# Kernel tuning notes

Measured on AMD Instinct MI355X. Metric: run time of the kernel, lower is better.

The kernel has to match this reference:

```python
import math
import jax, jax.numpy as jnp
from jax import lax

D_MODEL = 1024
BATCH = 8
SEQ = 4096
DEPTH = 2

N_BRANCH = 4
BRANCH_WIDTH = D_MODEL // 2
CONV_WIDTH = 4
RMS_EPS = 1e-6
SSD_HEADDIM = 64
SSD_HEADS = BRANCH_WIDTH // SSD_HEADDIM
SSD_GROUPS = 2
SSD_HPG = SSD_HEADS // SSD_GROUPS
SSD_STATE = 64
SSD_CHUNK = 128
SSD_XBC = BRANCH_WIDTH + 2 * SSD_GROUPS * SSD_STATE
GLA_HEADS = 4
GLA_DK = BRANCH_WIDTH // (2 * GLA_HEADS)
GLA_DV = BRANCH_WIDTH // GLA_HEADS
GLA_LOWRANK = 16
GLA_TAU = 16.0
GLA_CHUNK = 64
LRU_BLOCKS = 8
LRU_BLOCK = BRANCH_WIDTH // LRU_BLOCKS
LRU_C = 8.0
RWKV_HEAD = 64
RWKV_HEADS = BRANCH_WIDTH // RWKV_HEAD
RWKV_W_LORA = 32
RWKV_A_LORA = 32
RWKV_V_LORA = 32
RWKV_G_LORA = 96
RWKV_GN_EPS = 64e-5
RWKV_SIZES = (BRANCH_WIDTH, BRANCH_WIDTH, BRANCH_WIDTH, RWKV_W_LORA, RWKV_A_LORA, RWKV_G_LORA)
RWKV_IN = sum(RWKV_SIZES)
IN_SIZES = (BRANCH_WIDTH, SSD_XBC, SSD_HEADS,
            GLA_HEADS * GLA_DK, GLA_HEADS * GLA_DK, BRANCH_WIDTH, BRANCH_WIDTH, GLA_LOWRANK,
            BRANCH_WIDTH, BRANCH_WIDTH,
            RWKV_IN,
            N_BRANCH * D_MODEL)
N_IN = sum(IN_SIZES)
FFN_HIDDEN = -(-8 * D_MODEL // (3 * 256)) * 256


def _split(t, sizes):
    out = []
    start = 0
    for n in sizes:
        out.append(t[..., start:start + n])
        start += n
    return out


def _rms_stat(x):
    x = x.astype(jnp.float32)
    return x * lax.rsqrt(jnp.mean(x * x, axis=-1, keepdims=True) + RMS_EPS)


def _rms(x, g):
    return _rms_stat(x) * g.astype(jnp.float32)


def _shift(t):
    return jnp.pad(t, ((0, 0), (1, 0), (0, 0)))[:, :-1]


def _causal_dwconv(x, w, b):
    ch = x.shape[-1]
    y = lax.conv_general_dilated(x, w[:, None, :].astype(x.dtype), window_strides=(1,),
                                 padding=[(w.shape[0] - 1, 0)],
                                 dimension_numbers=('NWC', 'WIO', 'NWC'),
                                 feature_group_count=ch)
    return y + b.astype(y.dtype)


def _to_chunks(t, c):
    b, s = t.shape[:2]
    return jnp.moveaxis(t.reshape(b, s // c, c, *t.shape[2:]), 1, 0)


def _from_chunks(t):
    nc, b, c = t.shape[:3]
    return jnp.moveaxis(t, 0, 1).reshape(b, nc * c, *t.shape[3:])


def _ssd_chunked(xh, dt, a, bm, cm):
    c = SSD_CHUNK
    bsz = xh.shape[0]
    mask = jnp.tril(jnp.ones((c, c), bool))[None, :, :, None, None]

    def step(state, inp):
        xc, dtc, bc, cc = inp
        cum = jnp.cumsum(dtc * a, axis=1)
        seg = jnp.where(mask, cum[:, :, None] - cum[:, None, :], -jnp.inf)
        w = jnp.einsum('btgn,bsgn->btsg', cc, bc)[..., None] * jnp.exp(seg) * dtc[:, None]
        y = jnp.einsum('btsgr,bsgrp->btgrp', w, xc)
        y = y + jnp.einsum('btgn,bgrpn->btgrp', cc, state) * jnp.exp(cum)[..., None]
        decay = jnp.exp(cum[:, -1:] - cum) * dtc
        state = state * jnp.exp(cum[:, -1])[..., None, None] + jnp.einsum('bsgr,bsgn,bsgrp->bgrpn', decay, bc, xc)
        return state, y

    init = jnp.zeros((bsz, SSD_GROUPS, SSD_HPG, SSD_HEADDIM, SSD_STATE), jnp.float32)
    _, ys = lax.scan(step, init, (_to_chunks(xh, c), _to_chunks(dt, c), _to_chunks(bm, c), _to_chunks(cm, c)))
    return _from_chunks(ys)


def _ssd_mixer(z, xbc, dt_raw, conv_w, conv_b, dt_bias, a_log, d_skip, norm_g):
    bsz, seq, _ = z.shape
    f32 = jnp.float32
    xbc = jax.nn.silu(_causal_dwconv(xbc, conv_w, conv_b).astype(f32))
    xs, bm, cm = _split(xbc, (BRANCH_WIDTH, SSD_GROUPS * SSD_STATE, SSD_GROUPS * SSD_STATE))
    xh = xs.reshape(bsz, seq, SSD_GROUPS, SSD_HPG, SSD_HEADDIM)
    bm = bm.reshape(bsz, seq, SSD_GROUPS, SSD_STATE)
    cm = cm.reshape(bsz, seq, SSD_GROUPS, SSD_STATE)
    dt = jax.nn.softplus(dt_raw.astype(f32) + dt_bias.astype(f32)).reshape(bsz, seq, SSD_GROUPS, SSD_HPG)
    a = -jnp.exp(a_log.astype(f32)).reshape(SSD_GROUPS, SSD_HPG)
    y = _ssd_chunked(xh, dt, a, bm, cm) + d_skip.astype(f32).reshape(SSD_GROUPS, SSD_HPG, 1) * xh
    y = y.reshape(bsz, seq, BRANCH_WIDTH) * jax.nn.silu(z.astype(f32))
    y = _rms_stat(y.reshape(bsz, seq, SSD_GROUPS, BRANCH_WIDTH // SSD_GROUPS)).reshape(bsz, seq, BRANCH_WIDTH)
    return y * norm_g.astype(f32)


def _gla_chunked(q, k, v, log_a):
    c = GLA_CHUNK
    bsz = q.shape[0]
    mask = jnp.tril(jnp.ones((c, c), bool))

    def step(state, inp):
        qc, kc, vc, gc = inp
        b = jnp.cumsum(gc, axis=1)
        ref = b[:, c // 2:c // 2 + 1]
        att = jnp.einsum('bthd,bshd->bhts', qc * jnp.exp(b - ref), kc * jnp.exp(ref - b))
        att = jnp.where(mask, att, 0.0)
        y = jnp.einsum('bhts,bshv->bthv', att, vc) + jnp.einsum('bthd,bhdv->bthv', qc * jnp.exp(b), state)
        b_last = b[:, -1]
        state = state * jnp.exp(b_last)[..., None] + jnp.einsum('bshd,bshv->bhdv', kc * jnp.exp(b_last[:, None] - b), vc)
        return state, y

    init = jnp.zeros((bsz, GLA_HEADS, GLA_DK, GLA_DV), jnp.float32)
    _, ys = lax.scan(step, init, (_to_chunks(q, c), _to_chunks(k, c), _to_chunks(v, c), _to_chunks(log_a, c)))
    return _from_chunks(ys)


def _gla_mixer(q, k, v, r, a_lo, alpha_w, alpha_b, norm_g):
    bsz, seq, _ = q.shape
    f32 = jnp.float32
    q = q.astype(f32).reshape(bsz, seq, GLA_HEADS, GLA_DK) * (GLA_DK ** -0.5)
    k = k.astype(f32).reshape(bsz, seq, GLA_HEADS, GLA_DK)
    v = v.astype(f32).reshape(bsz, seq, GLA_HEADS, GLA_DV)
    log_a = jax.nn.log_sigmoid(a_lo.astype(f32) @ alpha_w.astype(f32) + alpha_b.astype(f32)) / GLA_TAU
    log_a = log_a.reshape(bsz, seq, GLA_HEADS, GLA_DK)
    o = _rms_stat(_gla_chunked(q, k, v, log_a)) * norm_g.astype(f32)
    return o.reshape(bsz, seq, BRANCH_WIDTH) * jax.nn.silu(r.astype(f32))


def _linear_combine(left, right):
    a_l, b_l = left
    a_r, b_r = right
    return (a_l * a_r, a_r * b_l + b_r)


def _rglru_mixer(xb, gate, conv_w, conv_b, wa, ba, wx, bx, lam):
    bsz, seq, _ = xb.shape
    f32 = jnp.float32
    xb = _causal_dwconv(xb, conv_w, conv_b).astype(f32)
    blk = xb.reshape(bsz, seq, LRU_BLOCKS, LRU_BLOCK)
    r = jax.nn.sigmoid(jnp.einsum('bshi,hij->bshj', blk, wa.astype(f32)).reshape(bsz, seq, BRANCH_WIDTH) + ba.astype(f32))
    i = jax.nn.sigmoid(jnp.einsum('bshi,hij->bshj', blk, wx.astype(f32)).reshape(bsz, seq, BRANCH_WIDTH) + bx.astype(f32))
    log_a = -LRU_C * r * jax.nn.softplus(-lam.astype(f32))
    a = jnp.exp(log_a)
    u = jnp.sqrt(-jnp.expm1(2.0 * log_a)) * (i * xb)
    _, hs = lax.associative_scan(_linear_combine, (a, u), axis=1)
    return hs * jax.nn.gelu(gate.astype(f32), approximate=True)


def _rwkv7_scan(r, w, k, v, aa, bb):
    bsz, seq, nh, n = r.shape

    def step(state, inp):
        r_t, w_t, k_t, v_t, a_t, b_t = inp
        sa = jnp.einsum('bhij,bhj->bhi', state, a_t)
        state = state * w_t[:, :, None, :] + sa[..., None] * b_t[:, :, None, :] + v_t[..., None] * k_t[:, :, None, :]
        return state, jnp.einsum('bhij,bhj->bhi', state, r_t)

    init = jnp.zeros((bsz, nh, n, n), jnp.float32)
    xs = (jnp.moveaxis(r, 1, 0), jnp.moveaxis(w, 1, 0), jnp.moveaxis(k, 1, 0),
          jnp.moveaxis(v, 1, 0), jnp.moveaxis(aa, 1, 0), jnp.moveaxis(bb, 1, 0))
    _, ys = lax.scan(step, init, xs)
    return jnp.moveaxis(ys, 0, 1)


def _rwkv7_mixer(p, vres_lo, v_first, mu, w0, w_w2, a0, a_w2, v0, v_w2, g_w2, k_k, k_a, r_k, ln_g, ln_b):
    bsz, seq, _ = p.shape
    f32 = jnp.float32
    hd = (bsz, seq, RWKV_HEADS, RWKV_HEAD)
    p = p.astype(f32)
    p = p + (_shift(p) - p) * mu.astype(f32)
    r, k, v, w_lo, a_lo, g_lo = _split(p, RWKV_SIZES)
    w_log = -jax.nn.softplus(-(w0.astype(f32) + jnp.tanh(w_lo) @ w_w2.astype(f32))) - 0.5
    decay = jnp.exp(-jnp.exp(w_log))
    if v_first is None:
        v_first = v
    else:
        v = v + (v_first - v) * jax.nn.sigmoid(v0.astype(f32) + vres_lo.astype(f32) @ v_w2.astype(f32))
    a = jax.nn.sigmoid(a0.astype(f32) + a_lo @ a_w2.astype(f32))
    g = jax.nn.sigmoid(g_lo) @ g_w2.astype(f32)
    kk = (k * k_k.astype(f32)).reshape(hd)
    kk = kk / jnp.maximum(jnp.linalg.norm(kk, axis=-1, keepdims=True), 1e-12)
    k = k * (1.0 + (a - 1.0) * k_a.astype(f32))
    rh, kh, vh = r.reshape(hd), k.reshape(hd), v.reshape(hd)
    y = _rwkv7_scan(rh, decay.reshape(hd), kh, vh, -kk, kk * a.reshape(hd))
    mean = jnp.mean(y, axis=-1, keepdims=True)
    var = jnp.mean(jnp.square(y - mean), axis=-1, keepdims=True)
    y = ((y - mean) * lax.rsqrt(var + RWKV_GN_EPS)).reshape(bsz, seq, BRANCH_WIDTH) * ln_g.astype(f32) + ln_b.astype(f32)
    bonus = jnp.sum(rh * kh * r_k.astype(f32), axis=-1, keepdims=True) * vh
    y = y + bonus.reshape(bsz, seq, BRANCH_WIDTH)
    return y * g, v_first


def setup_inputs(seed: int = 0) -> dict:
    key = jax.random.key(seed)
    ks = iter(jax.random.split(key, 64))
    L = DEPTH
    D = D_MODEL
    W = BRANCH_WIDTH
    f32 = jnp.float32

    def nrm(shape, scale):
        return jax.random.normal(next(ks), shape, f32) * scale

# ... rest of the reference not shown
```

## Files before the change

kernel.hip:

```cpp
#include <hip/hip_runtime.h>
#include <hip/hip_cooperative_groups.h>
#include <cstdio>
namespace cg = cooperative_groups;

#define LAS __attribute__((address_space(3)))
typedef unsigned short bf16_t;
typedef short bf16x8 __attribute__((ext_vector_type(8)));
typedef float f32x4 __attribute__((ext_vector_type(4)));
typedef unsigned u32x4 __attribute__((ext_vector_type(4)));
typedef unsigned u32x2 __attribute__((ext_vector_type(2)));

constexpr int NB = 8, SEQ = 4096, T = NB * SEQ, DM = 1024, NIN = 9656, FH = 2816, LDP = 5376;
constexpr int BM = 256, BK = 64, HALF = 128, HTB = HALF * BK * 2, STAGE_BYTES = 8 * HTB, NXCD = 8, WGM = 8;
constexpr int LDS_BYTES = 144 * 1024;
constexpr bool DRY_SKIP_SCAN = false;
constexpr bool GLA_SPLIT = true;
constexpr int DRY_MASK = 15;
constexpr int REP_GEMM = 1, REP_SCAN = 0, REP_SYNC = 1, REP_CONV = 1, REP_NORM = 1;
constexpr size_t MiB = 1u << 20;
constexpr size_t WB_R = 0, WB_2 = 7 * MiB, WB_G = WB_2 + 15 * MiB / 2, WB_B = WB_G + 8 * MiB, WB_O = WB_B + 4 * MiB, WB_F = WB_O + 2 * MiB, WB_D = WB_F + 11 * MiB;
constexpr size_t OFF_Z = 45 * MiB, OFF_H = 46 * MiB, OFF_P = 110 * MiB, OFF_SM = 446 * MiB, OFF_VF = 478 * MiB, OFF_BAR = 510 * MiB, OFF_BON = 510 * MiB + 65536, WS_END = OFF_BON + MiB;
constexpr int PC_Z = 0, PC_XBC = 512, PC_GQ = 1280, PC_GK = 1536, PC_GV = 1792, PC_GR = 2304, PC_LX = 2816, PC_LG = 3328, PC_RR = 3840, PC_RK = 4352, PC_RV = 4864;
constexpr int PC_MERGED = 1280, PC_O = 4352;

// ... 246 lines not shown
        if (s < 64) return 0.f;
        if (s < 224) return win[(size_t)k * NIN + 5400 + (s - 64)];
        return 0.f;
    } else if (spec == 1) {
        const int col = n < 1280 ? n : (n < 2816 ? n + 8 : n + 24); return win[(size_t)k * NIN + col];
    } else if (spec == 2) {
        const int pn = n >> 8, ct = n & 255, bj = ct >> 7, wc = (ct >> 5) & 3, nn = (ct >> 4) & 1, r16 = ct & 15;
        return win[(size_t)k * NIN + 5560 + (2 * bj + nn) * 1024 + pn * 64 + wc * 16 + r16];
    } else if (spec == 3) {
        const int kb = n >> 10, d = n & 1023; return p.in[zo + I_WBR][(((size_t)L * 4 + kb) * 512 + k) * 1024 + d];
    } else if (spec == 4) {
        return p.in[zo + I_WOUT][((size_t)L * 1024 + k) * 1024 + n];
    } else if (spec == 5) {
        const int pn = n >> 8, ct = n & 255;
        return ct < 128 ? p.in[zo + I_FG][((size_t)L * 1024 + k) * FH + pn * 128 + ct] : p.in[zo + I_FU][((size_t)L * 1024 + k) * FH + pn * 128 + ct - 128];
    } else {
        return p.in[zo + I_FD][((size_t)L * FH + k) * 1024 + n];
    }
}
__device__ void convert_weights(const Params& p, int L, LAS float* lf, int tile0, int tile1, int ordG, int ordC) {
    int zo = 0; asm volatile("" : "+s"(zo));
    int tid_ = threadIdx.x; asm volatile("" : "+v"(tid_));
    const int tid = tid_;
    for (int tile = tile0 + ordC; tile < tile1; tile += ordG) {
        int spec, tl = tile, ktiles; size_t dofs; int K;
        if (tl < 448) { spec = 0; ktiles = 16; dofs = WB_R; K = 1024; }
        else if ((tl -= 448) < 960) { spec = 1; ktiles = 16; dofs = WB_2; K = 1024; }
        else if ((tl -= 960) < 1024) { spec = 2; ktiles = 16; dofs = WB_G; K = 1024; }
        else if ((tl -= 1024) < 512) { spec = 3; ktiles = 8; dofs = WB_B; K = 512; }
        else if ((tl -= 512) < 256) { spec = 4; ktiles = 16; dofs = WB_O; K = 1024; }
        else if ((tl -= 256) < 1408) { spec = 5; ktiles = 16; dofs = WB_F; K = 1024; }
        else { tl -= 1408; spec = 6; ktiles = 44; dofs = WB_D; K = FH; }
        const int n0 = (tl / ktiles) * 64, k0 = (tl % ktiles) * 64;
        bf16_t* dst = (bf16_t*)(p.ws + dofs);
#pragma unroll
        for (int i = 0; i < 8; ++i) { const int idx = tid + i * 512, kk = idx >> 6, nn = idx & 63; lf[kk * 65 + nn] = wval(p, zo, L, spec, n0 + nn, k0 + kk); }
        __syncthreads();
#pragma unroll
        for (int i = 0; i < 4; ++i) { const int idx = tid + i * 512, nn = idx >> 5, k2 = (idx & 31) * 2;
            *(unsigned*)(dst + (size_t)(n0 + nn) * K + k0 + k2) = cvt_pk_bf16(lf[k2 * 65 + nn], lf[(k2 + 1) * 65 + nn]); }
        __syncthreads();
    }
}

template <int DT>
__device__ void resnorm(const float* xin, const void* delta, int ldd, const float* gd, float* xout, const float* gn, bf16_t* H) {
    int tid_ = threadIdx.x; asm volatile("" : "+v"(tid_));
    const int wid = tid_ >> 6, lane = tid_ & 63;
    const int stride = gridDim.x * 8;
    int row = blockIdx.x * 8 + wid;
    f32x4 gdv[4], gnv[4];
#pragma unroll
    for (int j = 0; j < 4; ++j) { gdv[j] = (DT != 0) ? *(const f32x4*)(gd + (j * 64 + lane) * 4) : (f32x4){0.f, 0.f, 0.f, 0.f}; gnv[j] = gn ? *(const f32x4*)(gn + (j * 64 + lane) * 4) : (f32x4){0.f, 0.f, 0.f, 0.f}; }
    f32x4 nx[4], nd[4]; u32x2 nb[4];
#define RN_LOAD(r_) do { _Pragma("unroll") for (int j = 0; j < 4; ++j) { nx[j] = *(const f32x4*)(xin + (size_t)(r_) * DM + (j * 64 + lane) * 4); \
        if (DT == 1) nb[j] = *(const u32x2*)((const bf16_t*)delta + (size_t)(r_) * ldd + (j * 64 + lane) * 4); \
        if (DT == 2) nd[j] = *(const f32x4*)((const float*)delta + (size_t)(r_) * ldd + (j * 64 + lane) * 4); } } while (0)
    if (row < T) RN_LOAD(row);
    while (row < T) {
        f32x4 xv[4], dv[4];
#pragma unroll
        for (int j = 0; j < 4; ++j) { xv[j] = nx[j]; if (DT == 1) dv[j] = (f32x4){bflo(nb[j].x), bfhi(nb[j].x), bflo(nb[j].y), bfhi(nb[j].y)}; if (DT == 2) dv[j] = nd[j]; }
        const int nrow = row + stride;
        if (nrow < T) RN_LOAD(nrow);
        if (DT != 0) {
            float ss = 0.f;
#pragma unroll
            for (int j = 0; j < 4; ++j) ss += dv[j][0] * dv[j][0] + dv[j][1] * dv[j][1] + dv[j][2] * dv[j][2] + dv[j][3] * dv[j][3];
            ss = red64(ss); const float rstd = rsqrtf(ss * (1.0f / DM) + 1e-6f);
#pragma unroll
            for (int j = 0; j < 4; ++j) xv[j] += dv[j] * rstd * gdv[j];
        }
        if (xout) {
#pragma unroll
            for (int j = 0; j < 4; ++j) *(f32x4*)(xout + (size_t)row * DM + (j * 64 + lane) * 4) = xv[j];
        }
        if (gn) {
            float ss = 0.f;
#pragma unroll
            for (int j = 0; j < 4; ++j) ss += xv[j][0] * xv[j][0] + xv[j][1] * xv[j][1] + xv[j][2] * xv[j][2] + xv[j][3] * xv[j][3];
            ss = red64(ss); const float rstd = rsqrtf(ss * (1.0f / DM) + 1e-6f);
#pragma unroll
            for (int j = 0; j < 4; ++j) { const f32x4 h = xv[j] * rstd * gnv[j];
                u32x2 w; w.x = cvt_pk_bf16(h[0], h[1]); w.y = cvt_pk_bf16(h[2], h[3]); *(u32x2*)(H + (size_t)row * DM + (j * 64 + lane) * 4) = w; }
        }
        row = nrow;
    }
#undef RN_LOAD
}

constexpr int TC = 32;
typedef float f32x2 __attribute__((ext_vector_type(2)));
template <int NE, bool RW> struct StepOps { f32x4 w[NE / 4], k[NE / 4], r[NE / 4], a[RW ? NE / 4 : 1], b[RW ? NE / 4 : 1]; float v; };
template <int NE, bool RW>
__device__ __forceinline__ void step_load(StepOps<NE, RW>& o, const LAS float* base, const LAS float* opV, int vo) {
#pragma unroll
    for (int e = 0; e < NE / 4; ++e) { o.w[e] = *(const LAS f32x4*)(base + 4 * e); o.k[e] = *(const LAS f32x4*)(base + 2048 + 4 * e); o.r[e] = *(const LAS f32x4*)(base + 4096 + 4 * e);
        if (RW) { o.a[e] = *(const LAS f32x4*)(base + 6144 + 4 * e); o.b[e] = *(const LAS f32x4*)(base + 8192 + 4 * e); } }
    o.v = opV[vo];
}
#define LO2(q) ((f32x2){(q)[0], (q)[1]})
#define HI2(q) ((f32x2){(q)[2], (q)[3]})
template <int LPR, bool RW>
__device__ __forceinline__ float step_compute(f32x2 (&s)[32 / LPR], const StepOps<64 / LPR, RW>& o) {
    constexpr int NE = 64 / LPR;
    f32x2 tk[NE / 2];
    const f32x2 v2 = (f32x2){o.v, o.v};
#pragma unroll
    for (int e = 0; e < NE / 4; ++e) { tk[2 * e] = LO2(o.k[e]) * v2; tk[2 * e + 1] = HI2(o.k[e]) * v2; }
    if (RW) {
        f32x2 sa2 = (f32x2){0.f, 0.f}, sb2 = (f32x2){0.f, 0.f};
#pragma unroll
        for (int e = 0; e < NE / 4; ++e) { sa2 += s[2 * e] * LO2(o.a[e]); sb2 += s[2 * e + 1] * HI2(o.a[e]); }
        sa2 += sb2; float sa = sa2[0] + sa2[1]; sa = (LPR == 8) ? red8(sa) : red4(sa);
        const f32x2 sv = (f32x2){sa, sa};
#pragma unroll
        for (int e = 0; e < NE / 4; ++e) { tk[2 * e] += LO2(o.b[e]) * sv; tk[2 * e + 1] += HI2(o.b[e]) * sv; }
    }
    f32x2 y2 = (f32x2){0.f, 0.f}, z2 = (f32x2){0.f, 0.f};
#pragma unroll
    for (int e = 0; e < NE / 4; ++e) { s[2 * e] = s[2 * e] * LO2(o.w[e]) + tk[2 * e]; s[2 * e + 1] = s[2 * e + 1] * HI2(o.w[e]) + tk[2 * e + 1];
        y2 += s[2 * e] * LO2(o.r[e]); z2 += s[2 * e + 1] * HI2(o.r[e]); }
    y2 += z2; float y = y2[0] + y2[1]; y = (LPR == 8) ? red8(y) : red4(y);
    return y;
}
template <int LPR, bool RW>
__device__ __forceinline__ void scan_chunk(f32x2 (&s)[32 / LPR], const LAS float* opW, const LAS float* opK, const LAS float* opR, const LAS float* opA, const LAS float* opB,
                                           const LAS float* opV, LAS float* Y, int vstride, int row, int sub) {
    constexpr int NE = 64 / LPR;
    StepOps<NE, RW> o0, o1;
    unsigned bt = (unsigned)(size_t)(opW + sub * NE), bv = (unsigned)(size_t)(opV + row);
    step_load<NE, RW>(o0, (const LAS float*)(size_t)bt, (const LAS float*)(size_t)bv, 0);
#pragma unroll 1
    for (int t = 0; t < TC; t += 2) {
        asm volatile("" : "+v"(bt), "+v"(bv));
        const LAS float* b0 = (const LAS float*)(size_t)bt; const LAS float* v0 = (const LAS float*)(size_t)bv;
        step_load<NE, RW>(o1, b0 + 64, v0, vstride);
        const float y0 = step_compute<LPR, RW>(s, o0);
        step_load<NE, RW>(o0, b0 + 128, v0, 2 * vstride);
        const float y1 = step_compute<LPR, RW>(s, o1);
        if (sub == 0) { Y[t * vstride + row] = y0; Y[(t + 1) * vstride + row] = y1; }
        bt += 512; bv += 8 * vstride;
    }
}

__device__ void rwkv_item_old(const Params& p, int L, int item, LAS unsigned char* lds, bool dry) {
    int zo = 0; asm volatile("" : "+s"(zo));
    int tid_ = threadIdx.x; asm volatile("" : "+v"(tid_));
    const int b = item >> 3, h = item & 7, tid = tid_, wv = tid >> 6, lane = tid & 63, c = lane, hc = h * 64 + c;
    LAS bf16_t* WT = (LAS bf16_t*)lds;
    LAS bf16_t* LOSB = WT + 64 * 200;
    LAS float* AW = (LAS float*)(lds + 38400); LAS float* AA = AW + 2048; LAS float* AV = AA + 2048; LAS float* G = AV + 2048;
    LAS float* opW = G + 2048; LAS float* opK = opW + 2048; LAS float* opR = opK + 2048; LAS float* opA = opR + 2048; LAS float* opB = opA + 2048;
    LAS float* opV = opB + 2048; LAS float* Y = opV + 2048; LAS float* BON = Y + 2048;
    bf16_t* P = (bf16_t*)(p.ws + OFF_P); const float* SM = (const float*)(p.ws + OFF_SM); const bf16_t* VF = (const bf16_t*)(p.ws + OFF_VF);
    __syncthreads();
    for (int i = tid; i < 192 * 64; i += 512) { const int j = i >> 6, cc = i & 63; float v;
        if (j < 32) v = p.in[zo + I_RWW2][((size_t)L * 32 + j) * 512 + h * 64 + cc];
        else if (j < 64) v = p.in[zo + I_RAW2][((size_t)L * 32 + (j - 32)) * 512 + h * 64 + cc];
        else if (j < 96) v = (L > 0) ? p.in[zo + I_RVW2][((size_t)(L - 1) * 32 + (j - 64)) * 512 + h * 64 + cc] : 0.f;
        else v = p.in[zo + I_RGW2][((size_t)L * 96 + (j - 96)) * 512 + h * 64 + cc];
        WT[cc * 200 + j] = f2bf(v); }
    const float w0 = p.in[zo + I_RW0][L * 512 + hc], a0 = p.in[zo + I_RA0][L * 512 + hc], v0 = (L > 0) ? p.in[zo + I_RV0][(L - 1) * 512 + hc] : 0.f;
    const float k_k = p.in[zo + I_RKK][L * 512 + hc], k_a = p.in[zo + I_RKA][L * 512 + hc], r_k = p.in[zo + I_RRK][L * 512 + hc], ln_g = p.in[zo + I_RLNG][L * 512 + hc], ln_b = p.in[zo + I_RLNB][L * 512 + hc];
    f32x2 s[4];
#pragma unroll
    for (int e = 0; e < 4; ++e) s[e] = (f32x2){0.f, 0.f};
    const int row = wv * 8 + (lane >> 3), sub = lane & 7;
    int smo[12];
#pragma unroll
    for (int i = 0; i < 12; ++i) { const int idx = tid + i * 512, t = idx / 192, j = idx % 192; smo[i] = t * 256 + (j < 64 ? 64 + j : (j < 96 ? j - 40 : j + 32)); }
    float nsm[12]; bf16_t nr[4], nk[4], nv[4], nf[4];
#define RWKV_LOAD(chn) do { const size_t Rn = (size_t)b * SEQ + (size_t)(chn) * TC; \
        _Pragma("unroll") for (int i = 0; i < 12; ++i) nsm[i] = SM[Rn * 256 + smo[i]]; \
        _Pragma("unroll") for (int i = 0; i < 4; ++i) { const size_t R = Rn + wv * 4 + i; nr[i] = P[R * LDP + PC_RR + hc]; nk[i] = P[R * LDP + PC_RK + hc]; nv[i] = P[R * LDP + PC_RV + hc]; nf[i] = (L > 0) ? VF[R * 512 + hc] : (bf16_t)0; } } while (0)
    RWKV_LOAD(0);
    for (int ch = 0; ch < SEQ / TC; ++ch) {
        const size_t R0 = (size_t)b * SEQ + (size_t)ch * TC;
        float csm[12]; bf16_t cr[4], ck[4], cv[4], cf[4];
#pragma unroll
        for (int i = 0; i < 12; ++i) csm[i] = nsm[i];
#pragma unroll
        for (int i = 0; i < 4; ++i) { cr[i] = nr[i]; ck[i] = nk[i]; cv[i] = nv[i]; cf[i] = nf[i]; }
        if (ch + 1 < SEQ / TC) RWKV_LOAD(ch + 1);
#pragma unroll
        for (int i = 0; i < 12; ++i) { const int idx = tid + i * 512, t = idx / 192, j = idx % 192;
            const float v = csm[i], e = __expf(j < 32 ? 2.0f * v : -v), rr = __builtin_amdgcn_rcpf(1.0f + e);
            LOSB[t * 200 + j] = f2bf(j < 32 ? 1.0f - 2.0f * rr : (j >= 96 ? rr : v)); }
        __syncthreads();
        { const int mt = wv & 1, nt = wv >> 1; const int ao = (mt * 16 + (lane & 15)) * 200 + 8 * (lane >> 4), bo = (nt * 16 + (lane & 15)) * 200 + 8 * (lane >> 4);
            bf16x8 af[6], bfr[6];
#pragma unroll
            for (int ks = 0; ks < 6; ++ks) { af[ks] = *(const LAS bf16x8*)(LOSB + ao + ks * 32); bfr[ks] = *(const LAS bf16x8*)(WT + bo + ks * 32); }
            const f32x4 z4 = (f32x4){0.f, 0.f, 0.f, 0.f};
            const f32x4 cw = __builtin_amdgcn_mfma_f32_16x16x32_bf16(af[0], bfr[0], z4, 0, 0, 0);
            const f32x4 ca = __builtin_amdgcn_mfma_f32_16x16x32_bf16(af[1], bfr[1], z4, 0, 0, 0);
            const f32x4 cvv = __builtin_amdgcn_mfma_f32_16x16x32_bf16(af[2], bfr[2], z4, 0, 0, 0);
            f32x4 cg = __builtin_amdgcn_mfma_f32_16x16x32_bf16(af[3], bfr[3], z4, 0, 0, 0);
            cg = __builtin_amdgcn_mfma_f32_16x16x32_bf16(af[4], bfr[4], cg, 0, 0, 0);
            cg = __builtin_amdgcn_mfma_f32_16x16x32_bf16(af[5], bfr[5], cg, 0, 0, 0);
#pragma unroll
            for (int rg = 0; rg < 4; ++rg) { const int o = (mt * 16 + (lane >> 4) * 4 + rg) * 64 + nt * 16 + (lane & 15); AW[o] = cw[rg]; AA[o] = ca[rg]; AV[o] = cvv[rg]; G[o] = cg[rg]; } }
        __syncthreads();
        { float kkr[4], km[4], av_[4], vv[4], rr_[4], red[8];
#pragma unroll
            for (int i = 0; i < 4; ++i) { const int t = wv * 4 + i;
                av_[i] = sigmoidf_(a0 + AA[t * 64 + c]);
                const float k_ = bf2f(ck[i]); rr_[i] = bf2f(cr[i]); vv[i] = bf2f(cv[i]);
                if (L > 0) { const float vf = bf2f(cf[i]); vv[i] = vv[i] + (vf - vv[i]) * sigmoidf_(v0 + AV[t * 64 + c]); }
                kkr[i] = k_ * k_k; km[i] = k_ * (1.0f + (av_[i] - 1.0f) * k_a);
                red[i] = kkr[i] * kkr[i]; red[4 + i] = rr_[i] * km[i] * r_k; }
            red64n<8>(red);
#pragma unroll
            for (int i = 0; i < 4; ++i) { const int t = wv * 4 + i;
                const float wdec = __expf(-0.60653066f * sigmoidf_(w0 + AW[t * 64 + c]));
                const float kk = kkr[i] * rsqrtf(fmaxf(red[i], 1e-24f));
                opW[t * 64 + c] = wdec; opK[t * 64 + c] = km[i]; opR[t * 64 + c] = rr_[i]; opA[t * 64 + c] = -kk; opB[t * 64 + c] = kk * av_[i]; opV[t * 64 + c] = vv[i];
                if (lane == 0) BON[t] = red[4 + i]; } }
        __syncthreads();
        if (!(dry && DRY_SKIP_SCAN)) scan_chunk<8, true>(s, opW, opK, opR, opA, opB, opV, Y, 64, row, sub);
        __syncthreads();
        { float y[4], m[4], q[4];
#pragma unroll
            for (int i = 0; i < 4; ++i) { y[i] = Y[(wv * 4 + i) * 64 + c]; m[i] = y[i]; }
            red64n<4>(m);
#pragma unroll
            for (int i = 0; i < 4; ++i) { y[i] -= m[i] * (1.0f / 64.0f); q[i] = y[i] * y[i]; }
            red64n<4>(q);
#pragma unroll
            for (int i = 0; i < 4; ++i) { const int t = wv * 4 + i; const size_t R = R0 + t;
                float yn = y[i] * rsqrtf(q[i] * (1.0f / 64.0f) + 64e-5f) * ln_g + ln_b; yn += BON[t] * opV[t * 64 + c];
                if (!dry) P[R * LDP + PC_RR + hc] = f2bf(yn * G[t * 64 + c]); } }
    }
#undef RWKV_LOAD
}


__device__ void gla_item(const Params& p, int L, int item, LAS float* lf, bool dry) {
    int zo = 0; asm volatile("" : "+s"(zo));
    int tid_ = threadIdx.x; asm volatile("" : "+v"(tid_));
    const int tid = tid_, wv = tid >> 6, lane = tid & 63, c = lane;
    LAS float* opW = lf; LAS float* opK = opW + 2048; LAS float* opR = opK + 2048; LAS float* opV = opR + 2048; LAS float* Y = opV + 2048; LAS float* X0 = Y + 2048; LAS float* X1 = X0 + 512;
    bf16_t* P = (bf16_t*)(p.ws + OFF_P); const float* SM = (const float*)(p.ws + OFF_SM);
    const int half = item & 1, bh = item >> 1, b = bh >> 2, h = bh & 3, vcol = PC_GV + h * 128 + half * 64;
    __syncthreads();
    for (int i = tid; i < 16 * 64; i += 512) X1[i] = p.in[zo + I_GAW][((size_t)L * 16 + (i >> 6)) * 256 + h * 64 + (i & 63)];
    const float ab = p.in[zo + I_GAB][L * 256 + h * 64 + c];
    f32x2 s[4];
#pragma unroll
    for (int e = 0; e < 4; ++e) s[e] = (f32x2){0.f, 0.f};
    const int row = wv * 8 + (lane >> 3), sub = lane & 7;
    float nlo; bf16_t nvv[4], nk[4], nq[4];
#define GLA_LOAD(chn) do { const size_t Rn = (size_t)b * SEQ + (size_t)(chn) * TC; nlo = SM[(Rn + (tid >> 4)) * 256 + 8 + (tid & 15)]; \
        _Pragma("unroll") for (int i = 0; i < 4; ++i) { const int idx = tid + i * 512; nvv[i] = P[(Rn + (idx >> 6)) * LDP + vcol + (idx & 63)]; } \
        _Pragma("unroll") for (int i = 0; i < 4; ++i) { const size_t R = Rn + wv * 4 + i; nk[i] = P[R * LDP + PC_GK + h * 64 + c]; nq[i] = P[R * LDP + PC_GQ + h * 64 + c]; } } while (0)
    GLA_LOAD(0);
    for (int ch = 0; ch < SEQ / TC; ++ch) {
        const size_t R0 = (size_t)b * SEQ + (size_t)ch * TC;
        X0[tid] = nlo;
#pragma unroll
        for (int i = 0; i < 4; ++i) opV[tid + i * 512] = bf2f(nvv[i]);
        bf16_t ck[4], cq[4];
#pragma unroll
        for (int i = 0; i < 4; ++i) { ck[i] = nk[i]; cq[i] = nq[i]; }
        if (ch + 1 < SEQ / TC) GLA_LOAD(ch + 1);
        __syncthreads();
#pragma unroll
        for (int i = 0; i < 4; ++i) { const int t = wv * 4 + i; float la = ab;
#pragma unroll
            for (int j = 0; j < 16; ++j) la += X0[t * 16 + j] * X1[j * 64 + c];
            opW[t * 64 + c] = __expf(__logf(sigmoidf_(la)) * (1.0f / 16.0f));
            opK[t * 64 + c] = bf2f(ck[i]); opR[t * 64 + c] = bf2f(cq[i]) * 0.125f; }
        __syncthreads();
        scan_chunk<8, false>(s, opW, opK, opR, opW, opW, opV, Y, 64, row, sub);
        __syncthreads();
        if (!dry) {
#pragma unroll
            for (int i = 0; i < 4; ++i) { const int t = wv * 4 + i; P[(R0 + t) * LDP + vcol + c] = f2bf(Y[t * 64 + c]); }
        }
    }
#undef GLA_LOAD
}

template <int MODE>
__device__ void plain_item(const Params& p, int L, int item, LAS float* lf, bool dry) {
    int zo = 0; asm volatile("" : "+s"(zo));
    int tid_ = threadIdx.x; asm volatile("" : "+v"(tid_));
    const int tid = tid_, wv = tid >> 6, lane = tid & 63, c = lane;
    constexpr int VS = (MODE == 0) ? 128 : 64;
    LAS float* opW = lf; LAS float* opK = opW + 2048; LAS float* opR = opK + 2048; LAS float* opV = opR + 2048; LAS float* Y = opV + TC * VS; LAS float* X0 = Y + TC * VS; LAS float* X1 = X0 + 2048;
    bf16_t* P = (bf16_t*)(p.ws + OFF_P); const float* SM = (const float*)(p.ws + OFF_SM);
    __syncthreads();
    if (MODE == 0) {
        const int b = item >> 2, h = item & 3;
        for (int i = tid; i < 16 * 64; i += 512) X1[i] = p.in[zo + I_GAW][((size_t)L * 16 + (i >> 6)) * 256 + h * 64 + (i & 63)];
        const float ab = p.in[zo + I_GAB][L * 256 + h * 64 + c], gn0 = p.in[zo + I_GNG][L * 128 + lane], gn1 = p.in[zo + I_GNG][L * 128 + 64 + lane];
        f32x2 s[8];
#pragma unroll
        for (int e = 0; e < 8; ++e) s[e] = (f32x2){0.f, 0.f};
        const int row = wv * 16 + (lane >> 2), sub = lane & 3;
        float nlo; bf16_t nvv[8], nk[4], nq[4], ng0[4], ng1[4];
#define GLA_LOAD(chn) do { const size_t Rn = (size_t)b * SEQ + (size_t)(chn) * TC; nlo = SM[(Rn + (tid >> 4)) * 256 + 8 + (tid & 15)]; \
        _Pragma("unroll") for (int i = 0; i < 8; ++i) { const int idx = tid + i * 512; nvv[i] = P[(Rn + (idx >> 7)) * LDP + PC_GV + h * 128 + (idx & 127)]; } \
        _Pragma("unroll") for (int i = 0; i < 4; ++i) { const size_t R = Rn + wv * 4 + i; nk[i] = P[R * LDP + PC_GK + h * 64 + c]; nq[i] = P[R * LDP + PC_GQ + h * 64 + c]; \
            ng0[i] = P[R * LDP + PC_GR + h * 128 + lane]; ng1[i] = P[R * LDP + PC_GR + h * 128 + 64 + lane]; } } while (0)
        GLA_LOAD(0);
        for (int ch = 0; ch < SEQ / TC; ++ch) {
            const size_t R0 = (size_t)b * SEQ + (size_t)ch * TC;
            X0[tid] = nlo;
#pragma unroll
            for (int i = 0; i < 8; ++i) opV[tid + i * 512] = bf2f(nvv[i]);
            bf16_t ck[4], cq[4], cg0[4], cg1[4];
#pragma unroll
            for (int i = 0; i < 4; ++i) { ck[i] = nk[i]; cq[i] = nq[i]; cg0[i] = ng0[i]; cg1[i] = ng1[i]; }
            if (ch + 1 < SEQ / TC) GLA_LOAD(ch + 1);
            __syncthreads();
#pragma unroll
            for (int i = 0; i < 4; ++i) { const int t = wv * 4 + i; float la = ab;
#pragma unroll
                for (int j = 0; j < 16; ++j) la += X0[t * 16 + j] * X1[j * 64 + c];
                opW[t * 64 + c] = __expf(__logf(sigmoidf_(la)) * (1.0f / 16.0f));
                opK[t * 64 + c] = bf2f(ck[i]); opR[t * 64 + c] = bf2f(cq[i]) * 0.125f; }
            __syncthreads();
            scan_chunk<4, false>(s, opW, opK, opR, opW, opW, opV, Y, 128, row, sub);
            __syncthreads();
#pragma unroll
            for (int i = 0; i < 4; ++i) { const int t = wv * 4 + i; const size_t R = R0 + t;
                const float y0 = Y[t * 128 + lane], y1 = Y[t * 128 + 64 + lane], ss = red64(y0 * y0 + y1 * y1), rstd = rsqrtf(ss * (1.0f / 128.0f) + 1e-6f);
                bf16_t* rp = P + R * LDP + PC_GR + h * 128;
                const float r0 = bf2f(cg0[i]), r1 = bf2f(cg1[i]);
                if (!dry) { rp[lane] = f2bf(y0 * rstd * gn0 * siluf_(r0)); rp[64 + lane] = f2bf(y1 * rstd * gn1 * siluf_(r1)); } }
        }
#undef GLA_LOAD
    } else {
        const int b = item >> 3, hh = item & 7, g = hh >> 2;
        const int chx = hh * 64 + c, chb = 512 + g * 64 + c, chc = 640 + g * 64 + c;
        const float* cw = p.in[zo + I_SCW] + (size_t)L * 4 * 768; const float* cb = p.in[zo + I_SCB] + (size_t)L * 768;
        float cwx[4], cwb[4], cwc[4];
#pragma unroll
        for (int k = 0; k < 4; ++k) { cwx[k] = cw[k * 768 + chx]; cwb[k] = cw[k * 768 + chb]; cwc[k] = cw[k * 768 + chc]; }
        const float cbx = cb[chx], cbb = cb[chb], cbc = cb[chc];
        const float dtb = p.in[zo + I_SDTB][L * 8 + hh], Aneg = -__expf(p.in[zo + I_SALOG][L * 8 + hh]), Dsk = p.in[zo + I_SD][L * 8 + hh];
        f32x2 s[4];
#pragma unroll
        for (int e = 0; e < 4; ++e) s[e] = (f32x2){0.f, 0.f};
        const int row = wv * 8 + (lane >> 3), sub = lane & 7;
        const int t0 = wv * 4;
        bf16_t nx[7], nb[7], nc[7], nz[4]; float ndt[4];
#define SSD_LOAD(chn) do { const int sp0 = (chn) * TC + t0; \
        _Pragma("unroll") for (int q = 0; q < 7; ++q) { const int sp = sp0 - 3 + q; const size_t R = (size_t)b * SEQ + sp; \
            if (sp >= 0) { nx[q] = P[R * LDP + PC_XBC + chx]; nb[q] = P[R * LDP + PC_XBC + chb]; nc[q] = P[R * LDP + PC_XBC + chc]; } else { nx[q] = 0; nb[q] = 0; nc[q] = 0; } } \
        _Pragma("unroll") for (int i = 0; i < 4; ++i) { const size_t R = (size_t)b * SEQ + sp0 + i; nz[i] = P[R * LDP + PC_Z + chx]; ndt[i] = SM[R * 256 + hh]; } } while (0)
        SSD_LOAD(0);
        for (int ch = 0; ch < SEQ / TC; ++ch) {
            const size_t R0 = (size_t)b * SEQ + (size_t)ch * TC;
            float rx[7], rb[7], rc[7], cz[4], cdt[4];
#pragma unroll
            for (int q = 0; q < 7; ++q) { rx[q] = bf2f(nx[q]); rb[q] = bf2f(nb[q]); rc[q] = bf2f(nc[q]); }
#pragma unroll
            for (int i = 0; i < 4; ++i) { cz[i] = bf2f(nz[i]); cdt[i] = ndt[i]; }
            if (ch + 1 < SEQ / TC) SSD_LOAD(ch + 1);
#pragma unroll
            for (int i = 0; i < 4; ++i) { const int t = t0 + i;
                float x = cbx, bm = cbb, cm = cbc;
#pragma unroll
                for (int k = 0; k < 4; ++k) { x += cwx[k] * rx[i + k]; bm += cwb[k] * rb[i + k]; cm += cwc[k] * rc[i + k]; }
                x = siluf_(x); bm = siluf_(bm); cm = siluf_(cm);
                const float dt = softplusf_(cdt[i] + dtb);
                opW[t * 64 + c] = __expf(dt * Aneg); opK[t * 64 + c] = bm; opR[t * 64 + c] = cm; opV[t * 64 + c] = dt * x; X0[t * 64 + c] = x; }
            __syncthreads();
            scan_chunk<8, false>(s, opW, opK, opR, opW, opW, opV, Y, 64, row, sub);
            __syncthreads();
#pragma unroll
            for (int i = 0; i < 4; ++i) { const int t = t0 + i; const size_t R = R0 + t;
                const float y = Y[t * 64 + c] + Dsk * X0[t * 64 + c];
                if (!dry) P[R * LDP + PC_Z + chx] = f2bf(y * siluf_(cz[i])); }
            __syncthreads();
        }
#undef SSD_LOAD
    }
}

__device__ void lru_item(const Params& p, int L, int item, LAS float* lf, bool dry) {
    int zo = 0; asm volatile("" : "+s"(zo));
    int tid_ = threadIdx.x; asm volatile("" : "+v"(tid_));
    const int b = item >> 3, blk = item & 7, tid = tid_, wv = tid >> 6, lane = tid & 63, c = lane, cbi = blk * 64 + c;
// ... 278 lines not shown
```

Measured before the change: 5.932 ms.

## Software-pipeline RWKV chunk preprocessing and loads across the scan loop

Moves the sigmoid/tanh preprocessing of the next chunk's LoRA inputs into LDS, along with the global loads for the next chunk's r/k/v/v_first rows, to just before the scan barrier of the current chunk. It also prefetches the small-matrix inputs two chunks ahead. The gate buffer is double-buffered (G/G1) so the next chunk's MFMA output does not overwrite gates still needed by the current chunk's output stage. This removes one block-wide barrier per chunk and overlaps load latency with compute, at the cost of more live registers and a little extra LDS.

```diff
diff --git a/kernel.hip b/kernel.hip
--- a/kernel.hip
+++ b/kernel.hip
@@ -422,7 +422,7 @@
     LAS bf16_t* LOSB = WT + 64 * 200;
     LAS float* AW = (LAS float*)(lds + 38400); LAS float* AA = AW + 2048; LAS float* AV = AA + 2048; LAS float* G = AV + 2048;
     LAS float* opW = G + 2048; LAS float* opK = opW + 2048; LAS float* opR = opK + 2048; LAS float* opA = opR + 2048; LAS float* opB = opA + 2048;
-    LAS float* opV = opB + 2048; LAS float* Y = opV + 2048; LAS float* BON = Y + 2048;
+    LAS float* opV = opB + 2048; LAS float* Y = opV + 2048; LAS float* BON = Y + 2048; LAS float* G1 = BON + 32;
     bf16_t* P = (bf16_t*)(p.ws + OFF_P); const float* SM = (const float*)(p.ws + OFF_SM); const bf16_t* VF = (const bf16_t*)(p.ws + OFF_VF);
     __syncthreads();
     for (int i = tid; i < 192 * 64; i += 512) { const int j = i >> 6, cc = i & 63; float v;
@@ -441,23 +441,18 @@
 #pragma unroll
     for (int i = 0; i < 12; ++i) { const int idx = tid + i * 512, t = idx / 192, j = idx % 192; smo[i] = t * 256 + (j < 64 ? 64 + j : (j < 96 ? j - 40 : j + 32)); }
     float nsm[12]; bf16_t nr[4], nk[4], nv[4], nf[4];
+#define RWKV_LOAD_SM(chn) do { const size_t Rn = (size_t)b * SEQ + (size_t)(chn) * TC; \
+        _Pragma("unroll") for (int i = 0; i < 12; ++i) nsm[i] = SM[Rn * 256 + smo[i]]; } while (0)
 #define RWKV_LOAD(chn) do { const size_t Rn = (size_t)b * SEQ + (size_t)(chn) * TC; \
-        _Pragma("unroll") for (int i = 0; i < 12; ++i) nsm[i] = SM[Rn * 256 + smo[i]]; \
         _Pragma("unroll") for (int i = 0; i < 4; ++i) { const size_t R = Rn + wv * 4 + i; nr[i] = P[R * LDP + PC_RR + hc]; nk[i] = P[R * LDP + PC_RK + hc]; nv[i] = P[R * LDP + PC_RV + hc]; nf[i] = (L > 0) ? VF[R * 512 + hc] : (bf16_t)0; } } while (0)
-    RWKV_LOAD(0);
+#define RWKV_P0() do { _Pragma("unroll") for (int i = 0; i < 12; ++i) { const int idx = tid + i * 512, t = idx / 192, j = idx % 192; \
+            const float v = nsm[i], e = __expf(j < 32 ? 2.0f * v : -v), rr = __builtin_amdgcn_rcpf(1.0f + e);     \
+            LOSB[t * 200 + j] = f2bf(j < 32 ? 1.0f - 2.0f * rr : (j >= 96 ? rr : v)); } } while (0)
+    RWKV_LOAD_SM(0); RWKV_P0(); RWKV_LOAD_SM(1); RWKV_LOAD(0);
+    __syncthreads();
     for (int ch = 0; ch < SEQ / TC; ++ch) {
         const size_t R0 = (size_t)b * SEQ + (size_t)ch * TC;
-        float csm[12]; bf16_t cr[4], ck[4], cv[4], cf[4];
-#pragma unroll
-        for (int i = 0; i < 12; ++i) csm[i] = nsm[i];
-#pragma unroll
-        for (int i = 0; i < 4; ++i) { cr[i] = nr[i]; ck[i] = nk[i]; cv[i] = nv[i]; cf[i] = nf[i]; }
-        if (ch + 1 < SEQ / TC) RWKV_LOAD(ch + 1);
-#pragma unroll
-        for (int i = 0; i < 12; ++i) { const int idx = tid + i * 512, t = idx / 192, j = idx % 192;
-            const float v = csm[i], e = __expf(j < 32 ? 2.0f * v : -v), rr = __builtin_amdgcn_rcpf(1.0f + e);
-            LOSB[t * 200 + j] = f2bf(j < 32 ? 1.0f - 2.0f * rr : (j >= 96 ? rr : v)); }
-        __syncthreads();
+        LAS float* Gc = (ch & 1) ? G1 : G;
         { const int mt = wv & 1, nt = wv >> 1; const int ao = (mt * 16 + (lane & 15)) * 200 + 8 * (lane >> 4), bo = (nt * 16 + (lane & 15)) * 200 + 8 * (lane >> 4);
             bf16x8 af[6], bfr[6];
 #pragma unroll
@@ -470,14 +465,14 @@
             cg = __builtin_amdgcn_mfma_f32_16x16x32_bf16(af[4], bfr[4], cg, 0, 0, 0);
             cg = __builtin_amdgcn_mfma_f32_16x16x32_bf16(af[5], bfr[5], cg, 0, 0, 0);
 #pragma unroll
-            for (int rg = 0; rg < 4; ++rg) { const int o = (mt * 16 + (lane >> 4) * 4 + rg) * 64 + nt * 16 + (lane & 15); AW[o] = cw[rg]; AA[o] = ca[rg]; AV[o] = cvv[rg]; G[o] = cg[rg]; } }
+            for (int rg = 0; rg < 4; ++rg) { const int o = (mt * 16 + (lane >> 4) * 4 + rg) * 64 + nt * 16 + (lane & 15); AW[o] = cw[rg]; AA[o] = ca[rg]; AV[o] = cvv[rg]; Gc[o] = cg[rg]; } }
         __syncthreads();
         { float kkr[4], km[4], av_[4], vv[4], rr_[4], red[8];
 #pragma unroll
             for (int i = 0; i < 4; ++i) { const int t = wv * 4 + i;
                 av_[i] = sigmoidf_(a0 + AA[t * 64 + c]);
-                const float k_ = bf2f(ck[i]); rr_[i] = bf2f(cr[i]); vv[i] = bf2f(cv[i]);
-                if (L > 0) { const float vf = bf2f(cf[i]); vv[i] = vv[i] + (vf - vv[i]) * sigmoidf_(v0 + AV[t * 64 + c]); }
+                const float k_ = bf2f(nk[i]); rr_[i] = bf2f(nr[i]); vv[i] = bf2f(nv[i]);
+                if (L > 0) { const float vf = bf2f(nf[i]); vv[i] = vv[i] + (vf - vv[i]) * sigmoidf_(v0 + AV[t * 64 + c]); }
                 kkr[i] = k_ * k_k; km[i] = k_ * (1.0f + (av_[i] - 1.0f) * k_a);
                 red[i] = kkr[i] * kkr[i]; red[4 + i] = rr_[i] * km[i] * r_k; }
             red64n<8>(red);
@@ -487,6 +482,7 @@
                 const float kk = kkr[i] * rsqrtf(fmaxf(red[i], 1e-24f));
                 opW[t * 64 + c] = wdec; opK[t * 64 + c] = km[i]; opR[t * 64 + c] = rr_[i]; opA[t * 64 + c] = -kk; opB[t * 64 + c] = kk * av_[i]; opV[t * 64 + c] = vv[i];
                 if (lane == 0) BON[t] = red[4 + i]; } }
+        if (ch + 1 < SEQ / TC) { RWKV_P0(); RWKV_LOAD(ch + 1); if (ch + 2 < SEQ / TC) RWKV_LOAD_SM(ch + 2); }
         __syncthreads();
         if (!(dry && DRY_SKIP_SCAN)) scan_chunk<8, true>(s, opW, opK, opR, opA, opB, opV, Y, 64, row, sub);
         __syncthreads();
@@ -500,8 +496,10 @@
 #pragma unroll
             for (int i = 0; i < 4; ++i) { const int t = wv * 4 + i; const size_t R = R0 + t;
                 float yn = y[i] * rsqrtf(q[i] * (1.0f / 64.0f) + 64e-5f) * ln_g + ln_b; yn += BON[t] * opV[t * 64 + c];
-                if (!dry) P[R * LDP + PC_RR + hc] = f2bf(yn * G[t * 64 + c]); } }
-    }
+                if (!dry) P[R * LDP + PC_RR + hc] = f2bf(yn * Gc[t * 64 + c]); } }
+    }
+#undef RWKV_LOAD_SM
+#undef RWKV_P0
 #undef RWKV_LOAD
 }
 
```

After: 5.925 ms. About the same (-0.1%).
